# Performance work log

Measured on AMD Instinct MI355X. Metric: run time of the kernel, lower is better.

The kernel has to match this reference:

```python
"""One inference step (1 trunk layer) of a hybrid decoder: parallel RetNet retention + S5 diagonal SSM branches,
Griffin-style sigmoid-gated merge, sandwich RMSNorm. The same weights serve a prompt group and a sample group.

Inputs:
  x_prompt    (BATCH, SEQ, D_MODEL)          new sequences, positions 0..SEQ-1
  x_sample    (DEC_BATCH, DEC_SEQ, D_MODEL)  new tokens at positions PAST_LEN..PAST_LEN+DEC_SEQ-1
  state_ret   (DEPTH, DEC_BATCH, RET_HEADS, RET_DK, RET_DV)  retention recurrent state
  state_s5_re (DEPTH, DEC_BATCH, S5_GROUPS, S5_P)            S5 complex state, real part
  state_s5_im (DEPTH, DEC_BATCH, S5_GROUPS, S5_P)            S5 complex state, imaginary part
  weights (leading DEPTH axis).
Output tuple:
  (y_prompt (BATCH,SEQ,D_MODEL), y_sample (DEC_BATCH,DEC_SEQ,D_MODEL),
   ret_prompt (DEPTH,BATCH,H,DK,DV), s5_re_prompt (DEPTH,BATCH,G,P), s5_im_prompt (DEPTH,BATCH,G,P),
   ret_sample (DEPTH,DEC_BATCH,H,DK,DV), s5_re_sample (DEPTH,DEC_BATCH,G,P), s5_im_sample (DEPTH,DEC_BATCH,G,P))
"""
import math
import jax, jax.numpy as jnp
from jax import lax
import numpy as np

D_MODEL = 2048
BATCH = 4
SEQ = 2048
DEPTH = 1
DEC_BATCH = 128
DEC_SEQ = 1
PAST_LEN = 16384

RET_WIDTH = 1024
RET_HEADS = 8
RET_DK = RET_WIDTH // RET_HEADS
RET_DV = RET_WIDTH // RET_HEADS
RET_CHUNK = 128
ROPE_BASE = 10000.0
S5_WIDTH = 1024
S5_GROUP = 16
S5_GROUPS = S5_WIDTH // S5_GROUP
S5_P = 64
S5_CHUNK = 128
DT_MIN = 1e-3
DT_MAX = 1e-1
EPS = 1e-6
IN_COLS = 4 * RET_WIDTH + 2 * S5_WIDTH + 2 * D_MODEL


F32 = jnp.float32


def rmsnorm(x, g):
    xf = x.astype(F32)
    y = xf * lax.rsqrt(jnp.mean(xf * xf, axis=-1, keepdims=True) + EPS) * g.astype(F32)
    return y.astype(x.dtype)


def rope(x, pos):
    half = x.shape[-1] // 2
    inv = ROPE_BASE ** (-jnp.arange(half, dtype=F32) / half)
    ang = pos.astype(F32)[:, None] * inv[None, :]
    cos = jnp.cos(ang)[None, :, None, :]
    sin = jnp.sin(ang)[None, :, None, :]
    x1, x2 = x[..., :half], x[..., half:]
    return jnp.concatenate([x1 * cos - x2 * sin, x1 * sin + x2 * cos], axis=-1)


def ret_log_gamma():
    return jnp.log(1.0 - 2.0 ** (-5.0 - jnp.arange(RET_HEADS, dtype=F32)))


def retention_chunk(q, k, v, s0, lg):
    c = q.shape[2]
    idx = jnp.arange(c, dtype=F32)
    diff = idx[:, None] - idx[None, :]
    mask = jnp.where(diff[None] >= 0, jnp.exp(jnp.maximum(diff, 0.0)[None] * lg[:, None, None]), 0.0)
    scores = jnp.einsum('bhqd,bhkd->bhqk', q, k) * mask[None]
    inner = jnp.einsum('bhqk,bhkv->bhqv', scores, v)
    q_dec = q * jnp.exp((idx[None, :] + 1.0) * lg[:, None])[None, :, :, None]
    cross = jnp.einsum('bhqd,bhdv->bhqv', q_dec, s0)
    k_dec = k * jnp.exp((c - 1.0 - idx[None, :]) * lg[:, None])[None, :, :, None]
    s_new = jnp.exp(c * lg)[None, :, None, None] * s0 + jnp.einsum('bhkd,bhkv->bhdv', k_dec, v)
    return inner + cross, s_new


def retention(q, k, v, pos, s0):
    bn, L, _ = q.shape
    q = rope(q.reshape(bn, L, RET_HEADS, RET_DK).astype(F32), pos)
    k = rope(k.reshape(bn, L, RET_HEADS, RET_DK).astype(F32), pos) * (RET_DK ** -0.5)
    v = v.reshape(bn, L, RET_HEADS, RET_DV).astype(F32)
    lg = ret_log_gamma()
    c = RET_CHUNK if L % RET_CHUNK == 0 else L
    nc = L // c

    def to_chunks(t):
        return t.reshape(bn, nc, c, RET_HEADS, t.shape[-1]).transpose(1, 0, 3, 2, 4)

    def step(s, qkv):
        qc, kc, vc = qkv
        o, s = retention_chunk(qc, kc, vc, s, lg)
        return s, o

    s_fin, o = lax.scan(step, s0.astype(F32), (to_chunks(q), to_chunks(k), to_chunks(v)))
    o = o.transpose(1, 0, 3, 2, 4).reshape(bn, L, RET_HEADS, RET_DV)
    mu = jnp.mean(o, axis=-1, keepdims=True)
    var = jnp.mean(jnp.square(o - mu), axis=-1, keepdims=True)
    o = (o - mu) * lax.rsqrt(var + EPS)
    return o.reshape(bn, L, RET_WIDTH), s_fin


def s5_combine(e1, e2):
    a1r, a1i, b1r, b1i = e1
    a2r, a2i, b2r, b2i = e2
    ar = a1r * a2r - a1i * a2i
    ai = a1r * a2i + a1i * a2r
    br = a2r * b1r - a2i * b1i + b2r
    bi = a2r * b1i + a2i * b1r + b2i
    return ar, ai, br, bi


def s5(u, x0r, x0i, lam_re, lam_im, log_dt, b_re, b_im, c_re, c_im, d_skip, w_glu, b_glu):
    bn, L, _ = u.shape
    u = u.reshape(bn, L, S5_GROUPS, S5_GROUP).astype(F32)
    lr, li = lam_re.astype(F32), lam_im.astype(F32)
    dt = jnp.exp(log_dt.astype(F32))[:, None]
    mag = jnp.exp(lr * dt)
    abar_r = mag * jnp.cos(li * dt)
    abar_i = mag * jnp.sin(li * dt)
    nr, ni = abar_r - 1.0, abar_i
    den = lr * lr + li * li
    coef_r = (nr * lr + ni * li) / den
    coef_i = (ni * lr - nr * li) / den
    br, bi = b_re.astype(F32), b_im.astype(F32)
    bbar_r = coef_r[:, :, None] * br - coef_i[:, :, None] * bi
    bbar_i = coef_r[:, :, None] * bi + coef_i[:, :, None] * br
    cr, ci = c_re.astype(F32), c_im.astype(F32)
    dsk = d_skip.astype(F32)
    c = S5_CHUNK if L % S5_CHUNK == 0 else L
    nc = L // c
    uc = u.reshape(bn, nc, c, S5_GROUPS, S5_GROUP).transpose(1, 0, 2, 3, 4)

    def step(carry, u_c):
        xr0, xi0 = carry
        bur = jnp.einsum('gpn,bcgn->bcgp', bbar_r, u_c)
        bui = jnp.einsum('gpn,bcgn->bcgp', bbar_i, u_c)
        ar = jnp.broadcast_to(abar_r, bur.shape)
        ai = jnp.broadcast_to(abar_i, bur.shape)
        A_r, A_i, X_r, X_i = lax.associative_scan(s5_combine, (ar, ai, bur, bui), axis=1)
        xr = X_r + A_r * xr0[:, None] - A_i * xi0[:, None]
        xi = X_i + A_r * xi0[:, None] + A_i * xr0[:, None]
        y = (jnp.einsum('gnp,bcgp->bcgn', cr, xr) - jnp.einsum('gnp,bcgp->bcgn', ci, xi)
             + dsk[None, None] * u_c)
        return (xr[:, -1], xi[:, -1]), y

    (sr, si), y = lax.scan(step, (x0r.astype(F32), x0i.astype(F32)), uc)
    y = y.transpose(1, 0, 2, 3, 4).reshape(bn, L, S5_WIDTH)
    y = jax.nn.gelu(y)
    y = y * jax.nn.sigmoid(y @ w_glu.astype(F32) + b_glu.astype(F32))
    return y, sr, si


def layer(x, pos, s_ret, s_re, s_im, g_pre, w_in, w_pa, w_pb, w_out, g_post,
          lam_re, lam_im, log_dt, b_re, b_im, c_re, c_im, d_skip, w_glu, b_glu):
    h = rmsnorm(x, g_pre)
    proj = h @ w_in
    splits = np.cumsum([RET_WIDTH, RET_WIDTH, RET_WIDTH, RET_WIDTH, S5_WIDTH, S5_WIDTH, D_MODEL]).tolist()
    q, k, v, za, ub, zb, ga, gb = jnp.split(proj, splits, axis=-1)
    ya, s_ret_new = retention(q, k, v, pos, s_ret)
    ya = (ya * jax.nn.silu(za.astype(F32))).astype(x.dtype) @ w_pa
    yb, s_re_new, s_im_new = s5(ub, s_re, s_im, lam_re, lam_im, log_dt, b_re, b_im, c_re, c_im, d_skip, w_glu, b_glu)
    yb = (yb * jax.nn.silu(zb.astype(F32))).astype(x.dtype) @ w_pb
    merged = jax.nn.sigmoid(ga) * ya + jax.nn.sigmoid(gb) * yb
    out = merged @ w_out
    return x + rmsnorm(out, g_post), s_ret_new, s_re_new, s_im_new


def setup_inputs(seed: int = 0) -> dict:
    key = jax.random.key(seed)
    ks = jax.random.split(key, 24)
    nrm = jax.random.normal
    n = jnp.arange(S5_P, dtype=F32)
    return {
        'x_prompt': nrm(ks[0], (BATCH, SEQ, D_MODEL), F32),
        'x_sample': nrm(ks[1], (DEC_BATCH, DEC_SEQ, D_MODEL), F32),
        'state_ret': 0.5 * nrm(ks[2], (DEPTH, DEC_BATCH, RET_HEADS, RET_DK, RET_DV), F32),
        'state_s5_re': 0.1 * nrm(ks[3], (DEPTH, DEC_BATCH, S5_GROUPS, S5_P), F32),
        'state_s5_im': 0.1 * nrm(ks[4], (DEPTH, DEC_BATCH, S5_GROUPS, S5_P), F32),
        'g_pre': 1.0 + 0.05 * nrm(ks[5], (DEPTH, D_MODEL), F32),
        'w_in': nrm(ks[6], (DEPTH, D_MODEL, IN_COLS), F32) * D_MODEL ** -0.5,
        'w_pa': nrm(ks[7], (DEPTH, RET_WIDTH, D_MODEL), F32) * RET_WIDTH ** -0.5,
        'w_pb': nrm(ks[8], (DEPTH, S5_WIDTH, D_MODEL), F32) * S5_WIDTH ** -0.5,
        'w_out': nrm(ks[9], (DEPTH, D_MODEL, D_MODEL), F32) * D_MODEL ** -0.5,
        'g_post': 1.0 + 0.05 * nrm(ks[10], (DEPTH, D_MODEL), F32),
        's5_lam_re': -0.5 + 0.01 * nrm(ks[11], (DEPTH, S5_GROUPS, S5_P), F32),
        's5_lam_im': math.pi * n + 0.01 * nrm(ks[12], (DEPTH, S5_GROUPS, S5_P), F32),
        's5_log_dt': jax.random.uniform(ks[13], (DEPTH, S5_GROUPS), F32, math.log(DT_MIN), math.log(DT_MAX)),
        's5_b_re': nrm(ks[14], (DEPTH, S5_GROUPS, S5_P, S5_GROUP), F32) * (2 * S5_GROUP) ** -0.5,
        's5_b_im': nrm(ks[15], (DEPTH, S5_GROUPS, S5_P, S5_GROUP), F32) * (2 * S5_GROUP) ** -0.5,
        's5_c_re': nrm(ks[16], (DEPTH, S5_GROUPS, S5_GROUP, S5_P), F32) * S5_P ** -0.5,
        's5_c_im': nrm(ks[17], (DEPTH, S5_GROUPS, S5_GROUP, S5_P), F32) * S5_P ** -0.5,
        's5_d': nrm(ks[18], (DEPTH, S5_GROUPS, S5_GROUP), F32),
        's5_w_glu': nrm(ks[19], (DEPTH, S5_WIDTH, S5_WIDTH), F32) * S5_WIDTH ** -0.5,
        's5_b_glu': 0.01 * nrm(ks[20], (DEPTH, S5_WIDTH), F32),
    }


def reference(x_prompt, x_sample, state_ret, state_s5_re, state_s5_im, g_pre, w_in, w_pa, w_pb, w_out, g_post,
              s5_lam_re, s5_lam_im, s5_log_dt, s5_b_re, s5_b_im, s5_c_re, s5_c_im, s5_d, s5_w_glu, s5_b_glu):
    bp, lp, _ = x_prompt.shape
    ds = x_sample.shape[1]
    pos_p = jnp.arange(lp, dtype=jnp.int32)
    pos_s = PAST_LEN + jnp.arange(ds, dtype=jnp.int32)
    hp, hs = x_prompt, x_sample
    rp, rep, imp, rs, res, ims = [], [], [], [], [], []
    for l in range(DEPTH):
        w = (g_pre[l], w_in[l], w_pa[l], w_pb[l], w_out[l], g_post[l], s5_lam_re[l], s5_lam_im[l], s5_log_dt[l],
             s5_b_re[l], s5_b_im[l], s5_c_re[l], s5_c_im[l], s5_d[l], s5_w_glu[l], s5_b_glu[l])
        zr = jnp.zeros((bp, RET_HEADS, RET_DK, RET_DV), F32)
        zs = jnp.zeros((bp, S5_GROUPS, S5_P), F32)
        hp, a, b, c = layer(hp, pos_p, zr, zs, zs, *w)
        rp.append(a); rep.append(b); imp.append(c)
        hs, a, b, c = layer(hs, pos_s, state_ret[l], state_s5_re[l], state_s5_im[l], *w)
        rs.append(a); res.append(b); ims.append(c)
    return (hp, hs, jnp.stack(rp), jnp.stack(rep), jnp.stack(imp), jnp.stack(rs), jnp.stack(res), jnp.stack(ims))
```

## Files before the change

### kernel.hip

```cpp
#include <hip/hip_runtime.h>
#include <cstdio>
#include <cstdint>

#ifndef MK_N_LAUNCHES
#define MK_N_LAUNCHES 7
#endif
#ifndef PROBE_SEQ
#define PROBE_SEQ 0, 1, 2, 130, 130, 130, 3, 4, 5, 6
#endif
#ifndef REP_PHASE
#define REP_PHASE -1
#endif

namespace pg8 {
#define PG8_LAS __attribute__((address_space(3)))
typedef unsigned short bf16_t;
typedef short bf16x8 __attribute__((ext_vector_type(8)));
typedef float f32x4 __attribute__((ext_vector_type(4)));
typedef float f32x2 __attribute__((ext_vector_type(2)));
typedef unsigned u32x4 __attribute__((ext_vector_type(4)));
typedef unsigned u32x2 __attribute__((ext_vector_type(2)));
constexpr int BM = 256, BK = 64, HALF = 128, HTB = HALF * BK * 2, STAGE_BYTES = 8 * HTB, NXCD = 8, WGM = 8;

__host__ __device__ __forceinline__ int lds_byte(int r, int c) { const int st = (r >> 4) * 2 + (c >> 5), rr = r & 15, cc = c & 31, ob = rr * 64 + cc * 2; return st * 1024 + (ob ^ (((ob >> 9) & 1) << 5)); }
__host__ __device__ __forceinline__ void stage_rc(int b, int& R, int& C) { const int st = b / 1024, sb = b % 1024, swz = sb ^ (((sb >> 9) & 1) << 5); R = (st >> 1) * 16 + swz / 64; C = (st & 1) * 32 + (swz % 64) / 2; }
__host__ __device__ __forceinline__ int perm32(int rho) { const int n = rho >> 4, i = rho & 15; return 8 * (i >> 2) + 4 * n + (i & 3); }

struct Unit { int pm, pn, z; };
struct Gemm { const bf16_t* A0; const bf16_t* B0; const bf16_t* A1; const bf16_t* B1; int K; };

struct StaticOrder {
    int nM, nN, nwg, G, c;
    __host__ __device__ void init(int M, int N, int G_, int c_) { nM = M / BM; nN = N / BM; nwg = nM * nN; G = G_; c = c_; }
    __host__ __device__ bool next(int i, Unit& u) const {
        const long L = (long)i * G + c; if (L >= nwg) return false;
        int wgid = (int)L; { const int q = nwg / NXCD, r = nwg % NXCD, xcd = wgid % NXCD, off = wgid / NXCD; wgid = (xcd < r ? xcd * (q + 1) : r * (q + 1) + (xcd - r) * q) + off; }
        const int nig = WGM * nN, gid = wgid / nig, fm = gid * WGM, gsz = (nM - fm) < WGM ? (nM - fm) : WGM;
        u.pm = fm + ((wgid % nig) % gsz); u.pn = (wgid % nig) / gsz; u.z = 0; return true;
    }
    __host__ __device__ int kofs(const Unit&, int) const { return 0; }
    __host__ __device__ int ktiles(const Unit&, int K) const { return K / BK; }
};
struct ProjOrder {
    StaticOrder so; int G, c;
    __host__ __device__ void init(int M, int N, int G_, int c_) { so.init(M, N, G_, c_); G = G_; c = c_; }
    __host__ __device__ bool next(int i, Unit& u) const {
        const long L = (long)i * G + c;
        if (L < so.nwg) return so.next(i, u);
        const int si = (int)(L - so.nwg); if (si >= 4 * so.nN) return false;
        u.pm = so.nM; u.pn = si % so.nN; u.z = 1 + si / so.nN; return true;
    }
    __host__ __device__ int kofs(const Unit& u, int) const { return u.z ? (u.z - 1) * 512 : 0; }
    __host__ __device__ int ktiles(const Unit& u, int K) const { return u.z ? 512 / BK : K / BK; }
};
struct PairOrder {
    int nM, nN, ntile, G, c;
    __host__ __device__ void init(int M, int N, int G_, int c_) { nM = M / BM; nN = N / BM; ntile = nM * nN; G = G_; c = c_; }
    __host__ __device__ bool next(int i, Unit& u) const {
        const long T = (long)(i >> 1) * G + c; if (T >= ntile) return false;
        u.pm = (int)(T % nM); u.pn = (int)(T / nM); u.z = i & 1; return true;
    }
// ... 113 lines not shown
    }
    PG8_WAIT_V(0);
    __builtin_amdgcn_s_waitcnt(0x0F70);
    if constexpr (!ALIGN_EPI) { if (wr == 0) PG8_BAR; }
    PG8_BAR;
    if constexpr (Epi::AFTER_DRAIN) E.fused(acc, cur, wr, wc, fr, fq, lds, wid, lane);
#undef PG8_SA
#undef PG8_SB
#undef PG8_STAGE
#undef PG8_LDA
#undef PG8_LDB
#undef PG8_MMA
#undef PG8_WAIT_V
#undef PG8_WAIT_L
#undef PG8_BAR
#undef PG8_SCHED
#undef PG8_PA
#undef PG8_PB
}
}

constexpr int NWAVES = 8, NTHR = NWAVES * 64;
constexpr int DM = 2048, SEQ = 2048, NBATCH = 4, MP = NBATCH * SEQ, MS = 128, MV = MP + MS, MPAD = 8448;
constexpr int RW = 1024, NH = 8, DK = 128, SW = 1024, SG = 64, SP = 64, SN = 16;
constexpr int INC = 10240;
constexpr int POS_S = 16384;
constexpr float EPSF = 1e-6f;
constexpr int N_PHASES = 7;

constexpr size_t O_YP = 0, O_YS = O_YP + (size_t)MP * DM, O_RP = O_YS + (size_t)MS * DM, O_REP = O_RP + (size_t)NBATCH * NH * DK * DK,
                 O_IMP = O_REP + (size_t)NBATCH * SG * SP, O_RS = O_IMP + (size_t)NBATCH * SG * SP, O_RES = O_RS + (size_t)MS * NH * DK * DK,
                 O_IMS = O_RES + (size_t)MS * SG * SP, O_END = O_IMS + (size_t)MS * SG * SP;
static_assert(O_END == 35422208, "output size");

constexpr size_t MiB = 1u << 20;
constexpr size_t WS_CTL = 0, CTL_ZERO_BYTES = 64 * 1024;
constexpr size_t WS_WIN = 1 * MiB;
constexpr size_t WS_WPA = WS_WIN + 40 * MiB;
constexpr size_t WS_WPB = WS_WPA + 4 * MiB;
constexpr size_t WS_WOUT = WS_WPB + 4 * MiB;
constexpr size_t WS_WGLU = WS_WOUT + 8 * MiB;
constexpr size_t WS_TAB = WS_WGLU + 2 * MiB;
constexpr size_t ACT1 = (size_t)MPAD * 1024 * 2;
constexpr size_t WS_H = WS_TAB + 2 * MiB;
constexpr size_t WS_Q = WS_H + 2 * ACT1, WS_K = WS_Q + ACT1, WS_V = WS_K + ACT1, WS_ZA = WS_V + ACT1, WS_UB = WS_ZA + ACT1, WS_ZB = WS_UB + ACT1;
constexpr size_t WS_GA = WS_ZB + ACT1, WS_GB = WS_GA + 2 * ACT1, WS_END = WS_GB + 2 * ACT1;
constexpr size_t WS_G8A = WS_GA, WS_G8B = WS_GA + 16 * MiB;
constexpr size_t WS_GAS = WS_GA + 40 * MiB, WS_GBS = WS_GAS + 1 * MiB;
constexpr size_t WS_AAB = WS_H;
constexpr size_t WS_Y = WS_GA + 44 * MiB;
constexpr size_t WS_MRG = WS_K;
constexpr size_t WS_OUT = WS_GA;
constexpr size_t WS_PS = WS_END;
constexpr size_t PS_SLAB = (size_t)MS * INC;
constexpr size_t WS_XS = WS_PS + 4 * PS_SLAB * 4;
constexpr size_t WS_XS2 = WS_XS + (size_t)MP * 8 * 4;
constexpr size_t WS_END2 = WS_XS2 + (size_t)MS * 128 * 4;
static_assert(WS_END2 <= 300 * MiB, "ws map");
constexpr size_t TB_COS = 0, TB_SIN = TB_COS + 2049 * 64 * 4, TB_AR = TB_SIN + 2049 * 64 * 4, TB_AI = TB_AR + 64 * 64 * 4,
                 TB_BR = TB_AI + 64 * 64 * 4, TB_BI = TB_BR + 64 * 64 * 16 * 4, TB_END = TB_BI + 64 * 64 * 16 * 4;
static_assert(TB_END <= 2 * MiB && (TB_SIN % 16) == 0 && (TB_AR % 16) == 0, "tables");

constexpr int CW_TMO = 0;
constexpr int CW_SEAM = 16384;
constexpr int CW_BAR = 4096;

constexpr int RING_BYTES = 131072, LDSCTL_OFF = RING_BYTES, MISC_OFF = LDSCTL_OFF + 320, LDS_BYTES = 147456;

#define GAS __attribute__((address_space(1)))
#define LAS __attribute__((address_space(3)))
typedef unsigned short bf16;
typedef unsigned v4u __attribute__((ext_vector_type(4)));
typedef unsigned v2u __attribute__((ext_vector_type(2)));
typedef float f32x4 __attribute__((ext_vector_type(4)));
typedef GAS unsigned gu32;
#define RLX_AGENT __ATOMIC_RELAXED, __HIP_MEMORY_SCOPE_AGENT
#define LDS_WAIT() asm volatile("s_waitcnt lgkmcnt(0)" ::: "memory")
#define VM_WAIT() asm volatile("s_waitcnt vmcnt(0)" ::: "memory")
__device__ __forceinline__ unsigned f2bf(float f) { unsigned u = __builtin_bit_cast(unsigned, f); return (u + 0x7fffu + ((u >> 16) & 1u)) >> 16; }
__device__ __forceinline__ unsigned pk2(float lo, float hi) { return f2bf(lo) | (f2bf(hi) << 16); }
__device__ __forceinline__ float bf2f(bf16 v) { return __uint_as_float((unsigned)v << 16); }

#define XB_TMO      128
#define XB_XCNT(j)  (256  + 64 * (j))
#define XB_XSUB(j)  (1280 + 64 * (j))
#define XB_XGEN(j)  (2304 + 64 * (j))
#define XB_TOP      3328
#define XB_TOPGEN   3392
#define XCD_BAR_WORDS 3456
#define XB_SPIN_CAP (1u << 20)
__device__ __forceinline__ unsigned xb_ld(unsigned* p)              { return __hip_atomic_load(p, __ATOMIC_RELAXED, __HIP_MEMORY_SCOPE_AGENT); }
__device__ __forceinline__ unsigned xb_add(unsigned* p, unsigned v) { return __hip_atomic_fetch_add(p, v, __ATOMIC_RELAXED, __HIP_MEMORY_SCOPE_AGENT); }
__device__ __forceinline__ unsigned xb_xcc_id() { return (unsigned)__builtin_amdgcn_s_getreg((3 << 11) | 20) & 0xFu; }
#define XB_SPIN(cond, bar) do { unsigned _sp = 0; while (cond) { __builtin_amdgcn_s_sleep(1); \
    if ((++_sp & 255u) == 0u) { if (xb_ld(&(bar)[XB_TMO])) break; if (_sp > XB_SPIN_CAP) { atomicAdd(&(bar)[XB_TMO], 1u); break; } } } } while (0)
struct XcdBarrier { unsigned* bar; unsigned x; volatile LAS unsigned* st; };
__device__ __forceinline__ XcdBarrier xcd_barrier_post(unsigned* bar, volatile LAS unsigned* st) {
    XcdBarrier b; b.bar = bar; b.x = xb_xcc_id(); b.st = st;
    if (threadIdx.x == 0) (void)xb_add(&bar[XB_XCNT(b.x)], 1u);
    return b;
}
__device__ __forceinline__ void xcd_barrier_complete(unsigned* bar, unsigned x, unsigned& nloc, unsigned& nx) {
    const unsigned G = gridDim.x * gridDim.y * gridDim.z;
    unsigned sum, cnt, mine, sp = 0u;
    for (;;) {
        sum = 0u; cnt = 0u; mine = 0u;
#pragma unroll
        for (unsigned j = 0; j < 16; ++j) { const unsigned c = xb_ld(&bar[XB_XCNT(j)]); sum += c; cnt += (c > 0u) ? 1u : 0u; mine = (j == x) ? c : mine; }
        if (sum == G) break;
        __builtin_amdgcn_s_sleep(1);
        if ((++sp & 255u) == 0u) { if (xb_ld(&bar[XB_TMO])) break; if (sp > XB_SPIN_CAP) { atomicAdd(&bar[XB_TMO], 1u); break; } }
    }
    nloc = mine > 0u ? mine : 1u; nx = cnt > 0u ? cnt : 1u;
}
__device__ __forceinline__ void xcd_barrier(const XcdBarrier& b) {
    asm volatile("s_waitcnt vmcnt(0)" ::: "memory");
    __syncthreads();
    if (threadIdx.x == 0) {
        unsigned* bar = b.bar;
        __builtin_amdgcn_s_waitcnt(0);
        unsigned nloc = b.st[0], nx = b.st[1];
        if (nloc == 0u) { xcd_barrier_complete(bar, b.x, nloc, nx); b.st[0] = nloc; b.st[1] = nx; }
        const unsigned old = xb_add(&bar[XB_XSUB(b.x)], 1u);
        const unsigned gen = old / nloc;
        if (old + 1u == (gen + 1u) * nloc) {
            __builtin_amdgcn_fence(__ATOMIC_RELEASE, "agent");
            asm volatile("s_waitcnt vmcnt(0)" ::: "memory");
            const unsigned og = xb_add(&bar[XB_TOP], 1u);
            const unsigned tg = og / nx;
            if (og + 1u == (tg + 1u) * nx) xb_add(&bar[XB_TOPGEN], 1u);
            else XB_SPIN(xb_ld(&bar[XB_TOPGEN]) == tg, bar);
            __builtin_amdgcn_fence(__ATOMIC_ACQUIRE, "agent");
            xb_add(&bar[XB_XGEN(b.x)], 1u);
            asm volatile("s_waitcnt vmcnt(0)" ::: "memory");
        } else {
            XB_SPIN(xb_ld(&bar[XB_XGEN(b.x)]) == gen, bar);
            __builtin_amdgcn_fence(__ATOMIC_ACQUIRE, "agent");
            asm volatile("s_waitcnt vmcnt(0)" ::: "memory");
        }
    }
    __syncthreads();
}

struct Args { const float* in[21]; float* out; unsigned char* ws; int ph_lo, ph_hi, li, pad; };
struct Frame {
    LAS unsigned char* lds;
    volatile LAS unsigned* MISC;
    int tid, lane, wave, vcu, G;
    float* out; unsigned char* ws;
};
#define FIN(i) (args.in[i])
template <int CTRL, int RMASK> __device__ __forceinline__ float dpp_f(float v) { return __builtin_bit_cast(float, __builtin_amdgcn_update_dpp(0, __builtin_bit_cast(int, v), CTRL, RMASK, 0xF, false)); }
__device__ __forceinline__ float wave_sum(float v) {
    v += dpp_f<0xB1, 0xF>(v);
    v += dpp_f<0x4E, 0xF>(v);
    v += dpp_f<0x141, 0xF>(v);
    v += dpp_f<0x140, 0xF>(v);
    v += dpp_f<0x142, 0xA>(v);
    v += dpp_f<0x143, 0xC>(v);
    return __builtin_bit_cast(float, __builtin_amdgcn_readlane(__builtin_bit_cast(int, v), 63));
}
__device__ __forceinline__ float gelu_tanh(float x) {
    const float u = 0.7978845608028654f * (x + 0.044715f * x * x * x);
    const float e = __expf(2.0f * u);
    const float th = 1.0f - 2.0f * __builtin_amdgcn_rcpf(e + 1.0f);
    return 0.5f * x * (1.0f + th);
}
__device__ __forceinline__ float sigmoidf_(float x) { return __builtin_amdgcn_rcpf(1.0f + __expf(-x)); }

__device__ __forceinline__ int win_rowmap(int n) {
    if (n >= 2048) return n;
    const int head = n >> 7, d = n & 127, nn = d >> 6, dd = d & 63, wc = dd >> 4, fq = (dd >> 2) & 3, j = dd & 3;
    return head * 128 + 32 * wc + 8 * fq + 4 * nn + j;
}
__device__ __forceinline__ void p0_tr_load(float (&wv)[32], const float* W, int N, int item, int lane) {
    const int nblk = N / 32, kb = item / nblk, nb = item % nblk, k0 = 64 * kb, n0 = 32 * nb;
#pragma unroll
    for (int i = 0; i < 32; ++i) wv[i] = __builtin_nontemporal_load(W + (size_t)(k0 + 2 * i + (lane >> 5)) * N + n0 + (lane & 31));
}
template <bool MAPQ>
__device__ __forceinline__ void p0_tr_finish(const float (&wv)[32], int K, int N, bf16* WT, LAS float* scr, int item, int lane, int kofs = 0) {
    const int nblk = N / 32, kb = item / nblk, nb = item % nblk, k0 = 64 * kb, n0 = 32 * nb;
#pragma unroll
    for (int i = 0; i < 32; ++i) scr[(2 * i + (lane >> 5)) * 33 + (lane & 31)] = wv[i];
    LDS_WAIT(); asm volatile("" ::: "memory");
    const int c = lane & 7;
#pragma unroll
    for (int j = 0; j < 4; ++j) { const int n = (lane >> 3) + 8 * j; const LAS float* s = scr + (8 * c) * 33 + n;
        v4u o; o.x = pk2(s[0 * 33], s[1 * 33]); o.y = pk2(s[2 * 33], s[3 * 33]); o.z = pk2(s[4 * 33], s[5 * 33]); o.w = pk2(s[6 * 33], s[7 * 33]);
        const int drow = MAPQ ? win_rowmap(n0 + n) : (n0 + n);
        *(GAS v4u*)(WT + (size_t)drow * K + kofs + k0 + 8 * c) = o; }
    LDS_WAIT(); asm volatile("" ::: "memory");
}
template <bool MAPQ>
__device__ __forceinline__ void p0_transpose_item(const float* W, int K, int N, bf16* WT, LAS float* scr, int item, int lane, int kofs = 0) {
    float wv[32]; p0_tr_load(wv, W, N, item, lane); p0_tr_finish<MAPQ>(wv, K, N, WT, scr, item, lane, kofs);
// ... 678 lines not shown
    if (v < v1) ret_sample_load(Scur, pc, args.in[2] + (size_t)v * DK * DK, PS, v, F.tid);
    for (; v < v1; v += nidle) {
        const bool hasn = v + nidle < v1;
        if (hasn) ret_sample_load(Snxt, pn, args.in[2] + (size_t)(v + nidle) * DK * DK, PS, v + nidle, F.tid);
        ret_sample_unit(F, v / NH, v % NH, Scur, pc, F.out + O_RS + (size_t)v * DK * DK);
        if (hasn) { pc[0] = pn[0]; pc[1] = pn[1];
#pragma unroll
            for (int i = 0; i < 8; ++i) Scur[i] = Snxt[i]; }
    }
}
__device__ __forceinline__ void sk_p3(Frame& F, const Args& args, int idx, int nidle);
template <int KS4>
__device__ __forceinline__ void skw_acc(f32x4 (&acc)[4], const bf16* X, const bf16* Wt, int K, int k0, int n0, int lane) {
    const int kq = lane >> 4;
    const bf16* xp = X + (size_t)(lane & 15) * K + k0 + 8 * kq;
    const bf16* wp = Wt + (size_t)(n0 + (lane & 15)) * K + k0 + 8 * kq;
    bf16x8 af[KS4][4], wf[KS4];
#pragma unroll
    for (int ks = 0; ks < KS4; ++ks) { wf[ks] = *(const bf16x8*)(wp + 32 * ks);
#pragma unroll
        for (int mt = 0; mt < 4; ++mt) af[ks][mt] = *(const bf16x8*)(xp + (size_t)mt * 16 * K + 32 * ks); }
#pragma unroll
    for (int ks = 0; ks < KS4; ++ks)
#pragma unroll
        for (int mt = 0; mt < 4; ++mt) acc[mt] = MFMA16(wf[ks], af[ks][mt], acc[mt]);
}
__device__ __forceinline__ f32x4 skw_reduce(Frame& F, const f32x4 (&acc)[4], int lane) {
    LAS f32x4* red = (LAS f32x4*)F.lds;
#pragma unroll
    for (int mt = 0; mt < 4; ++mt) red[(F.wave * 64 + 16 * mt + (lane & 15)) * 4 + (lane >> 4)] = acc[mt];
    LDS_WAIT(); __syncthreads();
    f32x4 sum = (f32x4){0.f, 0.f, 0.f, 0.f};
    if (F.tid < 256) {
#pragma unroll
        for (int wv = 0; wv < 8; ++wv) sum += red[wv * 256 + F.tid]; }
    LDS_WAIT(); __syncthreads();
    return sum;
}
__device__ __forceinline__ void sk_p3(Frame& F, const Args& args, int idx, int nidle) {
    for (int task = idx; task < 2 * (SW / 16); task += nidle) {
        const int ct = task >> 1, r0 = 64 * (task & 1);
        const int lane = launder(F.lane) & 63; f32x4 acc[4];
#pragma unroll
        for (int mt = 0; mt < 4; ++mt) acc[mt] = (f32x4){0.f, 0.f, 0.f, 0.f};
        skw_acc<4>(acc, (const bf16*)(F.ws + WS_Y) + (size_t)(MP + r0) * SW, (const bf16*)(F.ws + WS_WGLU), SW, 128 * F.wave, 16 * ct, lane);
        const f32x4 gsum = skw_reduce(F, acc, lane);
        const int tid = launder(F.tid) & 511;
        if (tid < 256) { const int m = r0 + (tid >> 2), n = 16 * ct + 4 * (tid & 3); const size_t off = (size_t)(MP + m) * SW + n;
            const f32x4 gg = gsum + *(const f32x4*)(args.in[20] + n), yv = ld4bf((const bf16*)(F.ws + WS_Y) + off), zv = ld4bf((const bf16*)(F.ws + WS_ZB) + off);
            f32x4 o; for (int e = 0; e < 4; ++e) o[e] = yv[e] * sigmoidf_(gg[e]) * zv[e];
            *(v2u*)((bf16*)(F.ws + WS_AAB) + (size_t)(MP + m) * (2 * SW) + SW + n) = pk4(o); }
    }
}
__device__ __forceinline__ void sk_p4(Frame& F) {
    for (int task = F.vcu; task < 2 * (DM / 16); task += F.G) {
        const int ct = task >> 1, r0 = 64 * (task & 1);
        const int lane = launder(F.lane) & 63; f32x4 acc[4];
        const bf16* X = (const bf16*)(F.ws + WS_AAB) + (size_t)(MP + r0) * 2 * RW;
#pragma unroll
        for (int mt = 0; mt < 4; ++mt) acc[mt] = (f32x4){0.f, 0.f, 0.f, 0.f};
        skw_acc<4>(acc, X, (const bf16*)(F.ws + WS_WPA), 2 * RW, 128 * F.wave, 16 * ct, lane);
        const f32x4 ya = skw_reduce(F, acc, lane);
#pragma unroll
        for (int mt = 0; mt < 4; ++mt) acc[mt] = (f32x4){0.f, 0.f, 0.f, 0.f};
        skw_acc<4>(acc, X, (const bf16*)(F.ws + WS_WPA), 2 * RW, RW + 128 * F.wave, 16 * ct, lane);
        const f32x4 yb = skw_reduce(F, acc, lane);
        const int tid = launder(F.tid) & 511;
        if (tid < 256) { const size_t goff = (size_t)(r0 + (tid >> 2)) * DM + 16 * ct + 4 * (tid & 3), off = goff + (size_t)MP * DM;
            const f32x4 o = ld4bf((const bf16*)(F.ws + WS_GAS) + goff) * ya + ld4bf((const bf16*)(F.ws + WS_GBS) + goff) * yb;
            *(v2u*)((bf16*)(F.ws + WS_MRG) + off) = pk4(o); }
    }
}
__device__ __forceinline__ void sk_p5(Frame& F) {
    for (int task = F.vcu; task < 2 * (DM / 16); task += F.G) {
        const int ct = task >> 1, r0 = 64 * (task & 1);
        const int lane = launder(F.lane) & 63; f32x4 acc[4];
        const bf16* X = (const bf16*)(F.ws + WS_MRG) + (size_t)(MP + r0) * DM;
#pragma unroll
        for (int mt = 0; mt < 4; ++mt) acc[mt] = (f32x4){0.f, 0.f, 0.f, 0.f};
        skw_acc<4>(acc, X, (const bf16*)(F.ws + WS_WOUT), DM, 256 * F.wave, 16 * ct, lane);
        skw_acc<4>(acc, X, (const bf16*)(F.ws + WS_WOUT), DM, 256 * F.wave + 128, 16 * ct, lane);
        const f32x4 o = skw_reduce(F, acc, lane);
        const int tid = launder(F.tid) & 511;
        if (tid < 256) *(v2u*)((bf16*)(F.ws + WS_OUT) + (size_t)(MP + r0 + (tid >> 2)) * DM + 16 * ct + 4 * (tid & 3)) = pk4(o);
    }
}

__device__ __forceinline__ void p6_load(v2u (&ov)[8], f32x4 (&xv)[8], const bf16* OUT, const Args& args, int m, int lane) {
    const float* xrow = m < MP ? args.in[0] + (size_t)m * DM : args.in[1] + (size_t)(m - MP) * DM;
    const GAS v2u* orow = (const GAS v2u*)(OUT + (size_t)m * DM) + lane; const GAS f32x4* xr = (const GAS f32x4*)xrow + lane;
#pragma unroll
    for (int j = 0; j < 8; ++j) { ov[j] = orow[64 * j]; xv[j] = __builtin_nontemporal_load(xr + 64 * j); }
}
__device__ __forceinline__ void p6_final(Frame& F, const Args& args) {
    const bf16* OUT = (const bf16*)(F.ws + WS_OUT);
    const int gw = F.vcu * NWAVES + F.wave, NGW = F.G * NWAVES;
    f32x4 gq[8];
    { const GAS f32x4* gr = (const GAS f32x4*)args.in[10] + F.lane;
#pragma unroll
      for (int j = 0; j < 8; ++j) gq[j] = gr[64 * j]; }
    v2u oa[8], ob[8]; f32x4 xa[8], xb[8];
    int m = gw;
    if (m < MV) p6_load(oa, xa, OUT, args, m, F.lane);
    for (; m < MV; m += NGW) {
        const bool hasn = m + NGW < MV;
        if (hasn) p6_load(ob, xb, OUT, args, m + NGW, F.lane);
        float* yrow = m < MP ? F.out + O_YP + (size_t)m * DM : F.out + O_YS + (size_t)(m - MP) * DM;
        f32x4 v[8]; float s = 0.f;
#pragma unroll
        for (int j = 0; j < 8; ++j) { v[j] = (f32x4){bf_lo(oa[j].x), bf_hi(oa[j].x), bf_lo(oa[j].y), bf_hi(oa[j].y)}; s += (v[j].x * v[j].x + v[j].y * v[j].y) + (v[j].z * v[j].z + v[j].w * v[j].w); }
        const float rstd = 1.0f / sqrtf(wave_sum(s) * (1.f / DM) + EPSF);
        GAS f32x4* yo = (GAS f32x4*)yrow + F.lane;
#pragma unroll
        for (int j = 0; j < 8; ++j) __builtin_nontemporal_store(xa[j] + v[j] * rstd * gq[j], yo + 64 * j);
        if (hasn) {
#pragma unroll
            for (int j = 0; j < 8; ++j) { oa[j] = ob[j]; xa[j] = xb[j]; } }
    }
}

__global__ void __launch_bounds__(NTHR, 2) fwd_kernel(Args args) {
    extern __shared__ __attribute__((aligned(16))) unsigned char lds[];
    Frame F;
    F.lds = (LAS unsigned char*)lds;
    F.MISC = (volatile LAS unsigned*)(F.lds + MISC_OFF);
    F.tid = threadIdx.x; F.lane = F.tid & 63; F.wave = __builtin_amdgcn_readfirstlane(F.tid >> 6);
    F.G = gridDim.x; { const int bx = blockIdx.x; F.vcu = (F.G % 8 == 0) ? (bx % 8) * (F.G / 8) + bx / 8 : bx; }
    F.out = args.out; F.ws = args.ws;
    for (int u = F.tid; u < (LDS_BYTES - LDSCTL_OFF) / 4; u += NTHR) ((LAS unsigned*)(F.lds + LDSCTL_OFF))[u] = 0u;
    __syncthreads();
    unsigned* ctl = (unsigned*)(args.ws + WS_CTL);
    XcdBarrier bar; bar.bar = ctl + CW_BAR + args.li * XCD_BAR_WORDS; bar.x = 0; bar.st = nullptr;
    const int lo = args.ph_lo, hi = args.ph_hi;
    if (hi - lo > 1) bar = xcd_barrier_post(ctl + CW_BAR + args.li * XCD_BAR_WORDS, F.MISC + 8);
#define IN(k) (lo <= (k) && (k) < hi)
#define BOTH(k) (IN(k) && IN((k) + 1))
#define GRID_BAR() xcd_barrier(bar)

    if (IN(0)) for (int rep = 0; rep < (REP_PHASE == 0 ? 2 : 1); ++rep) { p0_prologue(F, args); if (BOTH(0)) GRID_BAR(); }

    if (IN(1)) for (int rep = 0; rep < (REP_PHASE == 1 ? 2 : 1); ++rep) {
        pg8::Gemm g{(const bf16*)(F.ws + WS_H), (const bf16*)(F.ws + WS_WIN), nullptr, nullptr, DM};
        pg8::ProjOrder S; S.init(MP, INC, F.G, (int)blockIdx.x);
        EpiProj E{(bf16*)(F.ws + WS_Q), (bf16*)(F.ws + WS_K), (bf16*)(F.ws + WS_V), (bf16*)(F.ws + WS_ZA), (bf16*)(F.ws + WS_UB), (bf16*)(F.ws + WS_ZB), (bf16*)(F.ws + WS_GA), (bf16*)(F.ws + WS_GB),
                  (const float*)(F.ws + WS_TAB + TB_COS), (const float*)(F.ws + WS_TAB + TB_SIN), (float*)(F.ws + WS_PS)};
        { const int nun = MP / 256 * (INC / 256) + 4 * (INC / 256), rem = nun % F.G;
          if (rem == 0) p1_convert_rest(F, args, (int)blockIdx.x, F.G); else if ((int)blockIdx.x >= rem) p1_convert_rest(F, args, (int)blockIdx.x - rem, F.G - rem);
          __syncthreads(); }
        pg8::gemm_phase<EpiProj, pg8::ProjOrder, true, true>(F.lds, g, S, E);
        if (BOTH(1)) GRID_BAR();
    }

    if (IN(2)) for (int rep = 0; rep < (REP_PHASE == 2 ? 2 : 1); ++rep) { p2_phase(F, args, args.pad ? args.pad : 15); if (BOTH(2)) GRID_BAR(); }

    if (IN(3)) for (int rep = 0; rep < (REP_PHASE == 3 ? 2 : 1); ++rep) {
        pg8::Gemm g{(const bf16*)(F.ws + WS_Y), (const bf16*)(F.ws + WS_WGLU), nullptr, nullptr, SW};
        pg8::StaticOrder S; S.init(MP, SW, F.G, (int)blockIdx.x);
        EpiGlu E{(const bf16*)(F.ws + WS_Y), (const bf16*)(F.ws + WS_ZB), (bf16*)(F.ws + WS_AAB), args.in[20]};
        pg8::gemm_phase<EpiGlu, pg8::StaticOrder, true, true>(F.lds, g, S, E);
        if (F.G > 128) { if ((int)blockIdx.x >= 128) sk_p3(F, args, (int)blockIdx.x - 128, F.G - 128); } else sk_p3(F, args, (int)blockIdx.x, F.G);
        if (F.G == 256) { if ((int)blockIdx.x >= 128) p3_sample_ret(F, args, (int)blockIdx.x - 128, 128, 0, 768); else p3_sample_ret(F, args, (int)blockIdx.x, 128, 768, MS * NH); }
        else if (F.G > 128) { if ((int)blockIdx.x >= 128) p3_sample_ret(F, args, (int)blockIdx.x - 128, F.G - 128, 0, MS * NH); } else p3_sample_ret(F, args, (int)blockIdx.x, F.G, 0, MS * NH);
        if (BOTH(3)) GRID_BAR();
    }

    if (IN(4)) for (int rep = 0; rep < (REP_PHASE == 4 ? 2 : 1); ++rep) {
        pg8::Gemm g{(const bf16*)(F.ws + WS_AAB), (const bf16*)(F.ws + WS_WPA), nullptr, nullptr, 2 * RW};
        pg8::StaticOrder S; S.init(MP, DM, F.G, (int)blockIdx.x);
        EpiMerge E{(const unsigned char*)(F.ws + WS_G8A), (const unsigned char*)(F.ws + WS_G8B), (bf16*)(F.ws + WS_MRG)};
        sk_p4(F);
        pg8::gemm_phase<EpiMerge, pg8::StaticOrder, true, true>(F.lds, g, S, E);
        if (BOTH(4)) GRID_BAR();
    }

    const bool fuse5 = false;
    if (IN(5)) for (int rep = 0; rep < (REP_PHASE == 5 ? 2 : 1); ++rep) {
        pg8::Gemm g{(const bf16*)(F.ws + WS_MRG), (const bf16*)(F.ws + WS_WOUT), nullptr, nullptr, DM};
        pg8::StaticOrder S; S.init(MP, DM, F.G, (int)blockIdx.x);
        {
            EpiOutBf16 E{(bf16*)(F.ws + WS_OUT), DM};
            pg8::gemm_phase<EpiOutBf16, pg8::StaticOrder, true, true>(F.lds, g, S, E);
            sk_p5(F);
            if (BOTH(5)) GRID_BAR();
        }
    }

    if (IN(6) && !fuse5) for (int rep = 0; rep < (REP_PHASE == 6 ? 2 : 1); ++rep) { p6_final(F, args); if (REP_PHASE == 6 && rep == 0) GRID_BAR(); }
#undef IN
#undef BOTH
#undef GRID_BAR
}

extern "C" void kernel_launch(void* const* d_in, const int* in_sizes, int n_in, void* d_out, int out_size, void* d_ws, size_t ws_size, hipStream_t stream) {
    static int grid = 0;
    if (grid == 0) {
        if (n_in != 21 || out_size != (int)O_END || ws_size < WS_END2) { fprintf(stderr, "kernel_launch: unexpected shapes: n_in %d out %d ws %zu\n", n_in, out_size, ws_size); grid = -1; return; }
        int dev = 0, cus = 0, per_cu = 0;
        if (hipGetDevice(&dev) != hipSuccess || hipDeviceGetAttribute(&cus, hipDeviceAttributeMultiprocessorCount, dev) != hipSuccess) { grid = -1; return; }
        if (hipFuncSetAttribute((const void*)fwd_kernel, hipFuncAttributeMaxDynamicSharedMemorySize, LDS_BYTES) != hipSuccess) { fprintf(stderr, "kernel_launch: hipFuncSetAttribute failed\n"); grid = -1; return; }
        if (hipOccupancyMaxActiveBlocksPerMultiprocessor(&per_cu, (const void*)fwd_kernel, NTHR, LDS_BYTES) != hipSuccess || per_cu < 1) { fprintf(stderr, "kernel_launch: occupancy query says %d\n", per_cu); (void)hipGetLastError(); grid = -1; return; }
        grid = cus;
    }
    if (grid < 0) return;
    (void)hipMemsetAsync((char*)d_ws + WS_CTL, 0, CTL_ZERO_BYTES, stream);
    Args a{};
    for (int i = 0; i < 21; ++i) a.in[i] = (const float*)d_in[i];
    a.out = (float*)d_out; a.ws = (unsigned char*)d_ws;
#if MK_N_LAUNCHES == 1
    a.ph_lo = 0; a.ph_hi = N_PHASES; a.li = 0;
    hipLaunchKernelGGL(fwd_kernel, dim3(grid), dim3(NTHR), LDS_BYTES, stream, a);
#else
    { const int seq[] = {PROBE_SEQ};
      for (unsigned q = 0; q < sizeof(seq) / sizeof(seq[0]); ++q) { a.ph_lo = seq[q] & 15; a.ph_hi = (seq[q] & 15) + 1; a.li = 0; a.pad = seq[q] >> 4; hipLaunchKernelGGL(fwd_kernel, dim3(grid), dim3(NTHR), LDS_BYTES, stream, a); } }
#endif
}
```

Before: 674.9 us.

## Fuse phases into one persistent launch with split-K sample GEMMs and split barrier

Switches the default from seven per-phase launches to a single persistent kernel launch that runs every phase with grid barriers in between. The small sample-group GEMMs in phases 4 and 5 change from per-column reductions to an 8-way split-K MFMA pass that writes fp32 partials. The partials are reduced afterwards, in skx_merge for phase 4 and inside the final RMSNorm for phase 5. A split arrive/wait barrier lets the prompt GEMM in phase 5 overlap the wait for the sample merge. This removes launch overhead and serialization, at the cost of extra partial-buffer traffic and new spin-wait synchronization that could deadlock or time out.

```diff
diff --git a/kernel.hip b/kernel.hip
--- a/kernel.hip
+++ b/kernel.hip
@@ -3,10 +3,10 @@
 #include <cstdint>
 
 #ifndef MK_N_LAUNCHES
-#define MK_N_LAUNCHES 7
+#define MK_N_LAUNCHES 1
 #endif
 #ifndef PROBE_SEQ
-#define PROBE_SEQ 0, 1, 2, 130, 130, 130, 3, 4, 5, 6
+#define PROBE_SEQ 0, 1, 2, 3, 4, 5, 6
 #endif
 #ifndef REP_PHASE
 #define REP_PHASE -1
@@ -226,6 +226,7 @@
 constexpr size_t WS_MRG = WS_K;
 constexpr size_t WS_OUT = WS_GA;
 constexpr size_t WS_PS = WS_END;
+constexpr size_t WS_PART4 = WS_PS, WS_PART5 = WS_PS + 8 * MiB;
 constexpr size_t PS_SLAB = (size_t)MS * INC;
 constexpr size_t WS_XS = WS_PS + 4 * PS_SLAB * 4;
 constexpr size_t WS_XS2 = WS_XS + (size_t)MP * 8 * 4;
@@ -237,6 +238,7 @@
 
 constexpr int CW_TMO = 0;
 constexpr int CW_SEAM = 16384;
+constexpr int CW_SBD = MK_N_LAUNCHES == 1 ? 8192 : 49152;
 constexpr int CW_BAR = 4096;
 
 constexpr int RING_BYTES = 131072, LDSCTL_OFF = RING_BYTES, MISC_OFF = LDSCTL_OFF + 320, LDS_BYTES = 147456;
@@ -316,6 +318,27 @@
     __syncthreads();
 }
 
+#define SB_XCNT(j) (64 * (j))
+#define SB_TOP     1024
+#define SB_WORDS   1088
+__device__ __forceinline__ void split_arrive(const XcdBarrier& b, unsigned* sb) {
+    asm volatile("s_waitcnt vmcnt(0)" ::: "memory");
+    __syncthreads();
+    if (threadIdx.x == 0) {
+        unsigned nloc = b.st[0], nx = b.st[1];
+        if (nloc == 0u) { xcd_barrier_complete(b.bar, b.x, nloc, nx); b.st[0] = nloc; b.st[1] = nx; }
+        const unsigned old = xb_add(&sb[SB_XCNT(b.x)], 1u);
+        if (old + 1u == nloc) { __builtin_amdgcn_fence(__ATOMIC_RELEASE, "agent"); asm volatile("s_waitcnt vmcnt(0)" ::: "memory"); xb_add(&sb[SB_TOP], 1u); }
+    }
+}
+__device__ __forceinline__ void split_wait(const XcdBarrier& b, unsigned* sb) {
+    if (threadIdx.x == 0) {
+        const unsigned need = b.st[1]; unsigned sp = 0u;
+        while (xb_ld(&sb[SB_TOP]) < need) { __builtin_amdgcn_s_sleep(1); if (++sp > (1u << 22)) break; }
+        __builtin_amdgcn_fence(__ATOMIC_ACQUIRE, "agent");
+    }
+    __syncthreads();
+}
 struct Args { const float* in[21]; float* out; unsigned char* ws; int ph_lo, ph_hi, li, pad; };
 struct Frame {
     LAS unsigned char* lds;
@@ -1100,38 +1123,45 @@
             *(v2u*)((bf16*)(F.ws + WS_AAB) + (size_t)(MP + m) * (2 * SW) + SW + n) = pk4(o); }
     }
 }
-__device__ __forceinline__ void sk_p4(Frame& F) {
-    for (int task = F.vcu; task < 2 * (DM / 16); task += F.G) {
-        const int ct = task >> 1, r0 = 64 * (task & 1);
-        const int lane = launder(F.lane) & 63; f32x4 acc[4];
-        const bf16* X = (const bf16*)(F.ws + WS_AAB) + (size_t)(MP + r0) * 2 * RW;
-#pragma unroll
-        for (int mt = 0; mt < 4; ++mt) acc[mt] = (f32x4){0.f, 0.f, 0.f, 0.f};
-        skw_acc<4>(acc, X, (const bf16*)(F.ws + WS_WPA), 2 * RW, 128 * F.wave, 16 * ct, lane);
-        const f32x4 ya = skw_reduce(F, acc, lane);
-#pragma unroll
-        for (int mt = 0; mt < 4; ++mt) acc[mt] = (f32x4){0.f, 0.f, 0.f, 0.f};
-        skw_acc<4>(acc, X, (const bf16*)(F.ws + WS_WPA), 2 * RW, RW + 128 * F.wave, 16 * ct, lane);
-        const f32x4 yb = skw_reduce(F, acc, lane);
-        const int tid = launder(F.tid) & 511;
-        if (tid < 256) { const size_t goff = (size_t)(r0 + (tid >> 2)) * DM + 16 * ct + 4 * (tid & 3), off = goff + (size_t)MP * DM;
-            const f32x4 o = ld4bf((const bf16*)(F.ws + WS_GAS) + goff) * ya + ld4bf((const bf16*)(F.ws + WS_GBS) + goff) * yb;
-            *(v2u*)((bf16*)(F.ws + WS_MRG) + off) = pk4(o); }
-    }
-}
-__device__ __forceinline__ void sk_p5(Frame& F) {
-    for (int task = F.vcu; task < 2 * (DM / 16); task += F.G) {
-        const int ct = task >> 1, r0 = 64 * (task & 1);
-        const int lane = launder(F.lane) & 63; f32x4 acc[4];
-        const bf16* X = (const bf16*)(F.ws + WS_MRG) + (size_t)(MP + r0) * DM;
-#pragma unroll
-        for (int mt = 0; mt < 4; ++mt) acc[mt] = (f32x4){0.f, 0.f, 0.f, 0.f};
-        skw_acc<4>(acc, X, (const bf16*)(F.ws + WS_WOUT), DM, 256 * F.wave, 16 * ct, lane);
-        skw_acc<4>(acc, X, (const bf16*)(F.ws + WS_WOUT), DM, 256 * F.wave + 128, 16 * ct, lane);
-        const f32x4 o = skw_reduce(F, acc, lane);
-        const int tid = launder(F.tid) & 511;
-        if (tid < 256) *(v2u*)((bf16*)(F.ws + WS_OUT) + (size_t)(MP + r0 + (tid >> 2)) * DM + 16 * ct + 4 * (tid & 3)) = pk4(o);
-    }
+__device__ __forceinline__ void skx_partial(Frame& F, const bf16* X, const bf16* Wt, float* PART) {
+    for (int task = F.vcu; task < 256; task += F.G) {
+        const int sl = task >> 5, cb = task & 31;
+        const int lane = launder(F.lane) & 63, m15 = lane & 15, kq = lane >> 4, rq = F.wave & 3, chh = F.wave >> 2;
+        const bf16* xp = X + (size_t)(32 * rq + m15) * DM + 256 * sl + 8 * kq;
+        const bf16* wp = Wt + (size_t)(64 * cb + 32 * chh + m15) * DM + 256 * sl + 8 * kq;
+        bf16x8 af[2][8], wf[2][8];
+#pragma unroll
+        for (int t = 0; t < 2; ++t)
+#pragma unroll
+            for (int ks = 0; ks < 8; ++ks) { af[t][ks] = *(const bf16x8*)(xp + (size_t)t * 16 * DM + 32 * ks); wf[t][ks] = *(const bf16x8*)(wp + (size_t)t * 16 * DM + 32 * ks); }
+        f32x4 acc[2][2];
+#pragma unroll
+        for (int mt = 0; mt < 2; ++mt)
+#pragma unroll
+            for (int nt = 0; nt < 2; ++nt) acc[mt][nt] = (f32x4){0.f, 0.f, 0.f, 0.f};
+#pragma unroll
+        for (int ks = 0; ks < 8; ++ks)
+#pragma unroll
+            for (int mt = 0; mt < 2; ++mt)
+#pragma unroll
+                for (int nt = 0; nt < 2; ++nt) acc[mt][nt] = MFMA16(wf[nt][ks], af[mt][ks], acc[mt][nt]);
+        float* po = PART + ((size_t)sl * MS + 32 * rq + m15) * DM + 64 * cb + 32 * chh + 4 * kq;
+#pragma unroll
+        for (int mt = 0; mt < 2; ++mt)
+#pragma unroll
+            for (int nt = 0; nt < 2; ++nt) *(f32x4*)(po + (size_t)mt * 16 * DM + 16 * nt) = acc[mt][nt];
+    }
+}
+__device__ __forceinline__ void skx_merge(Frame& F) {
+    const float* P = (const float*)(F.ws + WS_PART4); constexpr size_t SL = (size_t)MS * DM;
+    const int tid = launder(F.tid) & 511;
+    if (tid < 256) for (int it = F.vcu * 256 + tid; it < MS * (DM / 4); it += F.G * 256) {
+        const size_t goff = (size_t)(it >> 9) * DM + 4 * (it & 511);
+        const float* p = P + goff;
+        const f32x4 ya = (*(const f32x4*)p + *(const f32x4*)(p + SL)) + (*(const f32x4*)(p + 2 * SL) + *(const f32x4*)(p + 3 * SL));
+        const f32x4 yb = (*(const f32x4*)(p + 4 * SL) + *(const f32x4*)(p + 5 * SL)) + (*(const f32x4*)(p + 6 * SL) + *(const f32x4*)(p + 7 * SL));
+        const f32x4 o = ld4bf((const bf16*)(F.ws + WS_GAS) + goff) * ya + ld4bf((const bf16*)(F.ws + WS_GBS) + goff) * yb;
+        *(v2u*)((bf16*)(F.ws + WS_MRG) + (size_t)MP * DM + goff) = pk4(o); }
 }
 
 __device__ __forceinline__ void p6_load(v2u (&ov)[8], f32x4 (&xv)[8], const bf16* OUT, const Args& args, int m, int lane) {
@@ -1147,11 +1177,27 @@
     { const GAS f32x4* gr = (const GAS f32x4*)args.in[10] + F.lane;
 #pragma unroll
       for (int j = 0; j < 8; ++j) gq[j] = gr[64 * j]; }
+    for (int r = F.vcu; r < MS; r += F.G) {
+        const int c = 256 * F.wave + 4 * F.lane; constexpr size_t SL = (size_t)MS * DM;
+        const float* p = (const float*)(F.ws + WS_PART5) + (size_t)r * DM + c;
+        const f32x4 xv = *(const f32x4*)(args.in[1] + (size_t)r * DM + c), gv = *(const f32x4*)(args.in[10] + c);
+        const f32x4 v = ((*(const f32x4*)p + *(const f32x4*)(p + SL)) + (*(const f32x4*)(p + 2 * SL) + *(const f32x4*)(p + 3 * SL))) + ((*(const f32x4*)(p + 4 * SL) + *(const f32x4*)(p + 5 * SL)) + (*(const f32x4*)(p + 6 * SL) + *(const f32x4*)(p + 7 * SL)));
+        const float ws_ = wave_sum((v.x * v.x + v.y * v.y) + (v.z * v.z + v.w * v.w));
+        LAS float* red = (LAS float*)F.lds;
+        if (F.lane == 0) red[F.wave] = ws_;
+        LDS_WAIT(); __syncthreads();
+        float tot = 0.f;
+#pragma unroll
+        for (int w8 = 0; w8 < NWAVES; ++w8) tot += red[w8];
+        const float rstd = 1.0f / sqrtf(tot * (1.f / DM) + EPSF);
+        __builtin_nontemporal_store(xv + v * rstd * gv, (f32x4*)(F.out + O_YS + (size_t)r * DM + c));
+        __syncthreads();
+    }
     v2u oa[8], ob[8]; f32x4 xa[8], xb[8];
     int m = gw;
-    if (m < MV) p6_load(oa, xa, OUT, args, m, F.lane);
-    for (; m < MV; m += NGW) {
-        const bool hasn = m + NGW < MV;
+    if (m < MP) p6_load(oa, xa, OUT, args, m, F.lane);
+    for (; m < MP; m += NGW) {
+        const bool hasn = m + NGW < MP;
         if (hasn) p6_load(ob, xb, OUT, args, m + NGW, F.lane);
         float* yrow = m < MP ? F.out + O_YP + (size_t)m * DM : F.out + O_YS + (size_t)(m - MP) * DM;
         f32x4 v[8]; float s = 0.f;
@@ -1180,7 +1226,7 @@
     unsigned* ctl = (unsigned*)(args.ws + WS_CTL);
     XcdBarrier bar; bar.bar = ctl + CW_BAR + args.li * XCD_BAR_WORDS; bar.x = 0; bar.st = nullptr;
     const int lo = args.ph_lo, hi = args.ph_hi;
-    if (hi - lo > 1) bar = xcd_barrier_post(ctl + CW_BAR + args.li * XCD_BAR_WORDS, F.MISC + 8);
+    bar = xcd_barrier_post(ctl + CW_BAR + args.li * XCD_BAR_WORDS, F.MISC + 8);
 #define IN(k) (lo <= (k) && (k) < hi)
 #define BOTH(k) (IN(k) && IN((k) + 1))
 #define GRID_BAR() xcd_barrier(bar)
@@ -1216,7 +1262,7 @@
         pg8::Gemm g{(const bf16*)(F.ws + WS_AAB), (const bf16*)(F.ws + WS_WPA), nullptr, nullptr, 2 * RW};
         pg8::StaticOrder S; S.init(MP, DM, F.G, (int)blockIdx.x);
         EpiMerge E{(const unsigned char*)(F.ws + WS_G8A), (const unsigned char*)(F.ws + WS_G8B), (bf16*)(F.ws + WS_MRG)};
-        sk_p4(F);
+        skx_partial(F, (const bf16*)(F.ws + WS_AAB) + (size_t)MP * DM, (const bf16*)(F.ws + WS_WPA), (float*)(F.ws + WS_PART4));
         pg8::gemm_phase<EpiMerge, pg8::StaticOrder, true, true>(F.lds, g, S, E);
         if (BOTH(4)) GRID_BAR();
     }
@@ -1227,8 +1273,12 @@
         pg8::StaticOrder S; S.init(MP, DM, F.G, (int)blockIdx.x);
         {
             EpiOutBf16 E{(bf16*)(F.ws + WS_OUT), DM};
+            unsigned* sbd = ctl + CW_SBD + args.li * SB_WORDS;
+            skx_merge(F);
+            split_arrive(bar, sbd);
             pg8::gemm_phase<EpiOutBf16, pg8::StaticOrder, true, true>(F.lds, g, S, E);
-            sk_p5(F);
+            split_wait(bar, sbd);
+            skx_partial(F, (const bf16*)(F.ws + WS_MRG) + (size_t)MP * DM, (const bf16*)(F.ws + WS_WOUT), (float*)(F.ws + WS_PART5));
             if (BOTH(5)) GRID_BAR();
         }
     }
@@ -1250,7 +1300,7 @@
         grid = cus;
     }
     if (grid < 0) return;
-    (void)hipMemsetAsync((char*)d_ws + WS_CTL, 0, CTL_ZERO_BYTES, stream);
+    (void)hipMemsetAsync((char*)d_ws + WS_CTL, 0, MK_N_LAUNCHES == 1 ? CTL_ZERO_BYTES : 256 * 1024, stream);
     Args a{};
     for (int i = 0; i < 21; ++i) a.in[i] = (const float*)d_in[i];
     a.out = (float*)d_out; a.ws = (unsigned char*)d_ws;
@@ -1259,6 +1309,6 @@
     hipLaunchKernelGGL(fwd_kernel, dim3(grid), dim3(NTHR), LDS_BYTES, stream, a);
 #else
     { const int seq[] = {PROBE_SEQ};
-      for (unsigned q = 0; q < sizeof(seq) / sizeof(seq[0]); ++q) { a.ph_lo = seq[q] & 15; a.ph_hi = (seq[q] & 15) + 1; a.li = 0; a.pad = seq[q] >> 4; hipLaunchKernelGGL(fwd_kernel, dim3(grid), dim3(NTHR), LDS_BYTES, stream, a); } }
+      for (unsigned q = 0; q < sizeof(seq) / sizeof(seq[0]); ++q) { a.ph_lo = seq[q] & 15; a.ph_hi = (seq[q] & 15) + 1; a.li = (int)q; a.pad = seq[q] >> 4; hipLaunchKernelGGL(fwd_kernel, dim3(grid), dim3(NTHR), LDS_BYTES, stream, a); } }
 #endif
 }
```

After: 646.4 us. -4.2%, faster.
